# Performance work log

Measured on AMD Instinct MI355X. Metric: run time of the kernel, lower is better.

## Reference

```python
"""Hybrid parallel-branch decoder trunk: DEPTH layers, each with four gated token-mixing branches and a conv-gated MLP.

Per layer (pre-norm residual):
  h = RMSNorm(x)
  one combined input projection h @ W_in, columns partitioned among:
    A  forgetting attention (FoX): softmax(q.k/sqrt(d) + F_t - F_s), F = cumsum(log sigmoid(forget logits)), QK-norm
    B  Griffin recurrent branch: causal conv(4) -> RG-LRU (associative scan) * gelu(gate branch)
    C  stick-breaking attention: A[t,s] = sigmoid(z_ts) * prod_{s<j<t} (1 - sigmoid(z_tj)), strictly causal
    M  cross-attention into 256 memory tokens (4 heads, QK-norm)
    G  four per-channel merge gates
  each branch -> its own (W_i -> D_MODEL) projection; mixed = sum_i sigmoid(G_i) * branch_i
  x += mixed @ W_out
  x += W_down( silu(causal_conv3(RMSNorm(x) @ W_gate)) * (RMSNorm(x) @ W_val) )

Inputs:  x (BATCH, SEQ, D_MODEL) float32, mem (BATCH, 256, D_MODEL) float32, per-layer parameters stacked on a leading DEPTH axis.
Output:  (BATCH, SEQ, D_MODEL).
"""
import jax, jax.numpy as jnp
from jax import lax

D_MODEL = 1024
BATCH = 2
SEQ = 8192
DEPTH = 4

N_MEM = 256
HEAD_DIM = 64
FOX_HEADS = D_MODEL // HEAD_DIM
FOX_W = FOX_HEADS * HEAD_DIM
SB_HEADS = D_MODEL // HEAD_DIM
SB_W = SB_HEADS * HEAD_DIM
LRU_W = D_MODEL
LRU_BLOCKS = D_MODEL // HEAD_DIM
LRU_BW = LRU_W // LRU_BLOCKS
LRU_CONV = 4
LRU_C = 8.0
MEM_HEADS = 4
MEM_HD = D_MODEL // MEM_HEADS
MEM_W = MEM_HEADS * MEM_HD
N_BRANCH = 4
BRANCH_W = D_MODEL
D_FF = ((8 * D_MODEL // 3 + 255) // 256) * 256
FFN_CONV = 3
Q_BLOCK = 128
EPS = 1e-6
N_IN = 3 * FOX_W + FOX_HEADS + 2 * LRU_W + 3 * SB_W + MEM_W + N_BRANCH * D_MODEL


def _column_slices():
    widths = (("fox_q", FOX_W), ("fox_k", FOX_W), ("fox_v", FOX_W), ("fox_f", FOX_HEADS),
              ("lru_x", LRU_W), ("lru_g", LRU_W),
              ("sb_q", SB_W), ("sb_k", SB_W), ("sb_v", SB_W),
              ("mem_q", MEM_W), ("gates", N_BRANCH * D_MODEL))
    out, start = {}, 0
    for name, w in widths:
        out[name] = (start, start + w)
        start += w
    return out


def _rms(x, g):
    x32 = x.astype(jnp.float32)
    y = x32 * lax.rsqrt(jnp.mean(x32 * x32, axis=-1, keepdims=True) + EPS)
    return (y * g.astype(jnp.float32)).astype(x.dtype)


def _causal_dwconv(x, w, b):
    k, s = w.shape[0], x.shape[1]
    xp = jnp.pad(x, ((0, 0), (k - 1, 0), (0, 0)))
    out = b
    for i in range(k):
        out = out + xp[:, i:i + s] * w[i]
    return out


def _heads(t, n):
    b, s, _ = t.shape
    return t.reshape(b, s, n, -1).transpose(0, 2, 1, 3)


def _merge_heads(t):
    b, h, s, d = t.shape
    return t.transpose(0, 2, 1, 3).reshape(b, s, h * d)


def _fox_attention(q, k, v, log_f):
    b, h, s, d = q.shape
    nb = s // Q_BLOCK
    scale = d ** -0.5
    cum_f = jnp.cumsum(log_f, axis=-1)
    q_blk = q.reshape(b, h, nb, Q_BLOCK, d).transpose(2, 0, 1, 3, 4)
    f_blk = cum_f.reshape(b, h, nb, Q_BLOCK).transpose(2, 0, 1, 3)
    k_pos = jnp.arange(s)

    def block(args):
        qi, fi, bi = args
        q_pos = bi * Q_BLOCK + jnp.arange(Q_BLOCK)
        logits = jnp.einsum('bhqd,bhkd->bhqk', qi, k) * scale + (fi[..., :, None] - cum_f[..., None, :])
        logits = jnp.where(k_pos[None, :] <= q_pos[:, None], logits, -jnp.inf)
        p = jax.nn.softmax(logits, axis=-1)
        return jnp.einsum('bhqk,bhkd->bhqd', p, v)

    out = lax.map(block, (q_blk, f_blk, jnp.arange(nb)))
    return out.transpose(1, 2, 0, 3, 4).reshape(b, h, s, d)


def _stick_breaking_attention(q, k, v):
    b, h, s, d = q.shape
    nb = s // Q_BLOCK
    scale = d ** -0.5
    q_blk = q.reshape(b, h, nb, Q_BLOCK, d).transpose(2, 0, 1, 3, 4)
    k_pos = jnp.arange(s)

    def block(args):
        qi, bi = args
        q_pos = bi * Q_BLOCK + jnp.arange(Q_BLOCK)
        causal = k_pos[None, :] < q_pos[:, None]
        z = jnp.einsum('bhqd,bhkd->bhqk', qi, k) * scale
        log_1m_beta = jnp.where(causal, jax.nn.log_sigmoid(-z), 0.0)
        excl = lax.cumsum(log_1m_beta, axis=3, reverse=True) - log_1m_beta
        weights = jnp.where(causal, jnp.exp(jax.nn.log_sigmoid(z) + excl), 0.0)
        return jnp.einsum('bhqk,bhkd->bhqd', weights, v)

    out = lax.map(block, (q_blk, jnp.arange(nb)))
    return out.transpose(1, 2, 0, 3, 4).reshape(b, h, s, d)


def _mem_attention(q, k, v):
    scale = q.shape[-1] ** -0.5
    p = jax.nn.softmax(jnp.einsum('bhsd,bhmd->bhsm', q, k) * scale, axis=-1)
    return jnp.einsum('bhsm,bhmd->bhsd', p, v)


def _rg_lru_branch(x, gate, conv_w, conv_b, w_a, b_a, w_x, b_x, lam):
    b, s, w = x.shape
    xc = _causal_dwconv(x, conv_w, conv_b).astype(jnp.float32)
    xg = xc.reshape(b, s, LRU_BLOCKS, LRU_BW)
    r = jax.nn.sigmoid(jnp.einsum('bsnd,nde->bsne', xg, w_a).reshape(b, s, w) + b_a)
    i = jax.nn.sigmoid(jnp.einsum('bsnd,nde->bsne', xg, w_x).reshape(b, s, w) + b_x)
    log_a = -LRU_C * r * jax.nn.softplus(-lam)
    a = jnp.exp(log_a)
    u = jnp.sqrt(-jnp.expm1(2.0 * log_a)) * (i * xc)

    def combine(c1, c2):
        a1, h1 = c1
        a2, h2 = c2
        return a1 * a2, a2 * h1 + h2

    _, hs = lax.associative_scan(combine, (a, u), axis=1)
    return hs * jax.nn.gelu(gate.astype(jnp.float32))


def setup_inputs(seed: int = 0) -> dict:
    key = jax.random.key(seed)
    ks = jax.random.split(key, 32)
    f32 = jnp.float32

    def nrm(k, shape, scale):
        return jax.random.normal(k, shape, f32) * scale

    def gain(k, shape):
        return 1.0 + 0.02 * jax.random.normal(k, shape, f32)

    res_scale = (2 * DEPTH) ** -0.5
    u = jax.random.uniform(ks[12], (DEPTH, LRU_W), f32, 0.9, 0.999)
    sig = u ** (1.0 / LRU_C)
    lru_lambda = jnp.log(sig) - jnp.log1p(-sig)
    return {
        "x": nrm(ks[0], (BATCH, SEQ, D_MODEL), 1.0),
        "mem": nrm(ks[1], (BATCH, N_MEM, D_MODEL), 1.0),
        "attn_norm_g": gain(ks[2], (DEPTH, D_MODEL)),
        "mem_norm_g": gain(ks[3], (DEPTH, D_MODEL)),
        "w_in": nrm(ks[4], (DEPTH, D_MODEL, N_IN), D_MODEL ** -0.5),
        "b_forget": jax.random.uniform(ks[5], (DEPTH, FOX_HEADS), f32, 2.0, 6.0),
        "fox_q_norm_g": gain(ks[6], (DEPTH, HEAD_DIM)),
        "fox_k_norm_g": gain(ks[7], (DEPTH, HEAD_DIM)),
        "lru_conv_w": nrm(ks[8], (DEPTH, LRU_CONV, LRU_W), LRU_CONV ** -0.5),
        "lru_conv_b": nrm(ks[9], (DEPTH, LRU_W), 0.01),
        "lru_w_a": nrm(ks[10], (DEPTH, LRU_BLOCKS, LRU_BW, LRU_BW), LRU_BW ** -0.5),
        "lru_b_a": nrm(ks[11], (DEPTH, LRU_W), 0.01),
        "lru_w_x": nrm(ks[13], (DEPTH, LRU_BLOCKS, LRU_BW, LRU_BW), LRU_BW ** -0.5),
        "lru_b_x": nrm(ks[14], (DEPTH, LRU_W), 0.01),
        "lru_lambda": lru_lambda,
        "w_mem_kv": nrm(ks[15], (DEPTH, D_MODEL, 2 * MEM_W), D_MODEL ** -0.5),
        "mem_q_norm_g": gain(ks[16], (DEPTH, MEM_HD)),
        "mem_k_norm_g": gain(ks[17], (DEPTH, MEM_HD)),
        "b_gate": nrm(ks[18], (DEPTH, N_BRANCH, D_MODEL), 0.01),
        "w_branch": nrm(ks[19], (DEPTH, N_BRANCH, BRANCH_W, D_MODEL), BRANCH_W ** -0.5),
        "w_out": nrm(ks[20], (DEPTH, D_MODEL, D_MODEL), D_MODEL ** -0.5 * res_scale),
        "ffn_norm_g": gain(ks[21], (DEPTH, D_MODEL)),
        "w_up": nrm(ks[22], (DEPTH, D_MODEL, 2 * D_FF), D_MODEL ** -0.5),
        "ffn_conv_w": nrm(ks[23], (DEPTH, FFN_CONV, D_FF), FFN_CONV ** -0.5),
        "ffn_conv_b": nrm(ks[24], (DEPTH, D_FF), 0.01),
        "w_down": nrm(ks[25], (DEPTH, D_FF, D_MODEL), D_FF ** -0.5 * res_scale),
    }


def reference(x, mem, attn_norm_g, mem_norm_g, w_in, b_forget, fox_q_norm_g, fox_k_norm_g,
              lru_conv_w, lru_conv_b, lru_w_a, lru_b_a, lru_w_x, lru_b_x, lru_lambda,
              w_mem_kv, mem_q_norm_g, mem_k_norm_g, b_gate, w_branch, w_out,
              ffn_norm_g, w_up, ffn_conv_w, ffn_conv_b, w_down):
    f32 = jnp.float32
    cols = _column_slices()
    b, s, _ = x.shape
    for l in range(DEPTH):
        h = _rms(x, attn_norm_g[l])
        w_l = w_in[l]

        def proj(name):
            lo, hi = cols[name]
            return h @ w_l[:, lo:hi]

        fq = _rms(_heads(proj("fox_q"), FOX_HEADS), fox_q_norm_g[l]).astype(f32)
        fk = _rms(_heads(proj("fox_k"), FOX_HEADS), fox_k_norm_g[l]).astype(f32)
        fv = _heads(proj("fox_v"), FOX_HEADS).astype(f32)
        log_f = jax.nn.log_sigmoid(proj("fox_f").astype(f32) + b_forget[l]).transpose(0, 2, 1)
        y_fox = _merge_heads(_fox_attention(fq, fk, fv, log_f))

        y_lru = _rg_lru_branch(proj("lru_x"), proj("lru_g"), lru_conv_w[l], lru_conv_b[l],
                               lru_w_a[l], lru_b_a[l], lru_w_x[l], lru_b_x[l], lru_lambda[l])

        sq = _heads(proj("sb_q"), SB_HEADS).astype(f32)
        sk = _heads(proj("sb_k"), SB_HEADS).astype(f32)
        sv = _heads(proj("sb_v"), SB_HEADS).astype(f32)
        y_sb = _merge_heads(_stick_breaking_attention(sq, sk, sv))

        mem_n = _rms(mem, mem_norm_g[l])
        w_kv = w_mem_kv[l]
        mk = _rms(_heads(mem_n @ w_kv[:, :MEM_W], MEM_HEADS), mem_k_norm_g[l]).astype(f32)
        mv = _heads(mem_n @ w_kv[:, MEM_W:], MEM_HEADS).astype(f32)
        mq = _rms(_heads(proj("mem_q"), MEM_HEADS), mem_q_norm_g[l]).astype(f32)
        y_mem = _merge_heads(_mem_attention(mq, mk, mv))

        branches = jnp.stack([y_fox, y_lru, y_sb, y_mem], axis=2).astype(x.dtype)
        gates = jax.nn.sigmoid(proj("gates").reshape(b, s, N_BRANCH, D_MODEL) + b_gate[l])
        projected = jnp.einsum('bsnc,ncd->bsnd', branches, w_branch[l])
        mixed = jnp.sum(gates * projected, axis=2)
        x = x + mixed @ w_out[l]

        h2 = _rms(x, ffn_norm_g[l])
        w_u = w_up[l]
        gate_pre = _causal_dwconv(h2 @ w_u[:, :D_FF], ffn_conv_w[l], ffn_conv_b[l])
        val = h2 @ w_u[:, D_FF:]
        x = x + (jax.nn.silu(gate_pre) * val) @ w_down[l]
    return x
```

## Files before the change

kernel.hip:

```cpp
#include <hip/hip_runtime.h>
#include <cstdio>
#include <cstdint>
#include <hip/hip_cooperative_groups.h>

typedef unsigned short bf16_t;
constexpr int BATCH = 2, SEQ = 8192, DM = 1024, DEPTH = 4, T = BATCH * SEQ;
constexpr int NMEM = 256, NIN = 13328, DFF = 2816;
constexpr float EPS = 1e-6f;
constexpr float LOG2E = 1.4426950408889634f;
constexpr float C2 = 0.125f * LOG2E;
constexpr float SB_THR = -104.0f;

__device__ __forceinline__ float bf2f(bf16_t b) { return __uint_as_float(((unsigned)b) << 16); }
__device__ __forceinline__ bf16_t f2bf(float f) { unsigned u = __float_as_uint(f); return (bf16_t)((u + 0x7fffu + ((u >> 16) & 1u)) >> 16); }
__device__ __forceinline__ float bfr(float f) { return bf2f(f2bf(f)); }
__device__ __forceinline__ float wave_sum(float v) {
#pragma unroll
    for (int o = 1; o < 64; o <<= 1) v += __shfl_xor(v, o);
    return v;
}
__device__ __forceinline__ float softplusf(float x) { return fmaxf(x, 0.f) + log1pf(__expf(-fabsf(x))); }
__device__ __forceinline__ float logsigmoidf(float x) { return -softplusf(-x); }
__device__ __forceinline__ float sigmoidf_(float x) { return 1.f / (1.f + __expf(-x)); }
__device__ __forceinline__ float gelu_tanh(float x) { const float u = 0.7978845608028654f * (x + 0.044715f * x * x * x); return 0.5f * x * (1.f + tanhf(u)); }
// ... 881 lines not shown
#pragma unroll
                for (int bj = 0; bj < 2; ++bj) { const u32x4 gw = *(const u32x4*)(gp + bj * 128); const f32x4 b0 = *(const f32x4*)(bg + gcol0 + bj * 128), b1 = *(const f32x4*)(bg + gcol0 + bj * 128 + 4);
                    f32x4 v0 = acc[ai][bj][m][0], v1 = acc[ai][bj][m][1];
                    v0[0] *= fast_sigmoid(blo(gw.x) + b0[0]); v0[1] *= fast_sigmoid(bhi(gw.x) + b0[1]); v0[2] *= fast_sigmoid(blo(gw.y) + b0[2]); v0[3] *= fast_sigmoid(bhi(gw.y) + b0[3]);
                    v1[0] *= fast_sigmoid(blo(gw.z) + b1[0]); v1[1] *= fast_sigmoid(bhi(gw.z) + b1[1]); v1[2] *= fast_sigmoid(blo(gw.w) + b1[2]); v1[3] *= fast_sigmoid(bhi(gw.w) + b1[3]);
                    if (i > 0) { v0 += *(const f32x4*)(MIXF + mo + bj * 128); v1 += *(const f32x4*)(MIXF + mo + bj * 128 + 4); }
                    if (i < 3) { *(f32x4*)(MIXF + mo + bj * 128) = v0; *(f32x4*)(MIXF + mo + bj * 128 + 4) = v1; }
                    else { u32x4 w; w.x = pk2(v0[0], v0[1]); w.y = pk2(v0[2], v0[3]); w.z = pk2(v1[0], v1[1]); w.w = pk2(v1[2], v1[3]); *(u32x4*)(MIXED + mo + bj * 128) = w; } }
                asm volatile("" ::: "memory"); }
    } };
struct EpiSexp { static constexpr bool PERM = true, AFTER_DRAIN = false; bf16_t* E; const float* mqss; float* esum; const float* cb;
    __device__ __forceinline__ void operator()(const AccT& acc, const pg8::Unit& u, int wr, int wc, int fr, int fq) const {
        const int row0 = u.pm * 256 + wr * 64 + fr, col0 = u.pn * 256 + wc * 32 + 8 * fq; const float shift = cb[0];
#pragma unroll
        for (int ai = 0; ai < 2; ++ai)
#pragma unroll
            for (int m = 0; m < 4; ++m) { const int row = row0 + ai * 128 + m * 16; const f32x4 p = *(const f32x4*)(mqss + (size_t)row * 16 + u.pn * 4);
                const float sc = rsqrtf(((p[0] + p[1]) + (p[2] + p[3])) * (1.f / 256.f) + EPS) * (1.f / 16.f); bf16_t* rowp = E + (size_t)row * DM + col0; float sum = 0.f;
#pragma unroll
                for (int bj = 0; bj < 2; ++bj) { const f32x4 v0 = acc[ai][bj][m][0], v1 = acc[ai][bj][m][1]; u32x4 w;
                    w.x = pk2(__expf(v0[0] * sc - shift), __expf(v0[1] * sc - shift)); w.y = pk2(__expf(v0[2] * sc - shift), __expf(v0[3] * sc - shift));
                    w.z = pk2(__expf(v1[0] * sc - shift), __expf(v1[1] * sc - shift)); w.w = pk2(__expf(v1[2] * sc - shift), __expf(v1[3] * sc - shift));
                    *(u32x4*)(rowp + bj * 128) = w;
                    sum += (blo(w.x) + bhi(w.x)) + (blo(w.y) + bhi(w.y)) + (blo(w.z) + bhi(w.z)) + (blo(w.w) + bhi(w.w)); }
                sum += __shfl_xor(sum, 16); sum += __shfl_xor(sum, 32); if (fq == 0) esum[(size_t)row * 16 + u.pn * 4 + wc] = sum;
                asm volatile("" ::: "memory"); }
    } };
struct EpiMemPV { static constexpr bool PERM = true, AFTER_DRAIN = false; bf16_t* Y; const float* esum;
    __device__ __forceinline__ void operator()(const AccT& acc, const pg8::Unit& u, int wr, int wc, int fr, int fq) const {
        const int row0 = u.pm * 256 + wr * 64 + fr, col0 = u.pn * 256 + wc * 32 + 8 * fq;
#pragma unroll
        for (int ai = 0; ai < 2; ++ai)
#pragma unroll
            for (int m = 0; m < 4; ++m) { const int row = row0 + ai * 128 + m * 16; const f32x4 p = *(const f32x4*)(esum + (size_t)row * 16 + u.pn * 4);
                const float il = 1.f / ((p[0] + p[1]) + (p[2] + p[3])); bf16_t* rowp = Y + (size_t)row * DM + col0;
#pragma unroll
                for (int bj = 0; bj < 2; ++bj) { const f32x4 v0 = acc[ai][bj][m][0] * il, v1 = acc[ai][bj][m][1] * il; u32x4 w; w.x = pk2(v0[0], v0[1]); w.y = pk2(v0[2], v0[3]); w.z = pk2(v1[0], v1[1]); w.w = pk2(v1[2], v1[3]);
                    *(u32x4*)(rowp + bj * 128) = w; }
                asm volatile("" ::: "memory"); }
    } };

__device__ __forceinline__ void tr_item(const float* __restrict__ W, int ldw, bf16_t* __restrict__ WT, int ldk, int nblk, LAS float* scr, int item, int lane, int ncopies, int cstride) {
    const int kb = item / nblk, nb = item % nblk, k0 = 64 * kb, n0 = 32 * nb;
#pragma unroll
    for (int i = 0; i < 32; ++i) { const int kk = 2 * i + (lane >> 5); scr[kk * 33 + (lane & 31)] = W[(size_t)(k0 + kk) * ldw + n0 + (lane & 31)]; }
    LDS_WAIT(); asm volatile("" ::: "memory");
    const int c = lane & 7;
#pragma unroll
    for (int j = 0; j < 4; ++j) { const int n = (lane >> 3) + 8 * j; const LAS float* s = scr + (8 * c) * 33 + n;
        u32x4 o; o.x = pk2(s[0 * 33], s[1 * 33]); o.y = pk2(s[2 * 33], s[3 * 33]); o.z = pk2(s[4 * 33], s[5 * 33]); o.w = pk2(s[6 * 33], s[7 * 33]);
        for (int cp = 0; cp < ncopies; ++cp) *(u32x4*)(WT + (size_t)(n0 + n) * ldk + k0 + 8 * c + cp * cstride) = o; }
    LDS_WAIT(); asm volatile("" ::: "memory");
}
__device__ __forceinline__ void norm_row(const float* __restrict__ xrow, const float* __restrict__ g, bf16_t* __restrict__ hrow, const LAS float* WfT, bool do_logf, const float* __restrict__ bfg, float* __restrict__ LOGF, int row, int lane) {
    const f32x4* xr = (const f32x4*)xrow; const f32x4* gr = (const f32x4*)g;
    f32x4 v[4]; float ss = 0.f;
#pragma unroll
    for (int j = 0; j < 4; ++j) { v[j] = xr[lane + 64 * j]; ss += (v[j][0] * v[j][0] + v[j][1] * v[j][1]) + (v[j][2] * v[j][2] + v[j][3] * v[j][3]); }
    ss = wave_sum(ss);
    const float rstd = rsqrtf(ss * (1.f / DM) + EPS);
#pragma unroll
    for (int j = 0; j < 4; ++j) { v[j] = v[j] * rstd * gr[lane + 64 * j];
        uint2 o; o.x = pk2(v[j][0], v[j][1]); o.y = pk2(v[j][2], v[j][3]); ((uint2*)hrow)[lane + 64 * j] = o; }
    if (do_logf) {
        float mine = 0.f;
#pragma unroll 4
        for (int h = 0; h < 16; ++h) { float p = 0.f;
#pragma unroll
            for (int j = 0; j < 4; ++j) { const f32x4 w = *(const LAS f32x4*)(WfT + h * 1024 + (lane + 64 * j) * 4); p += (v[j][0] * w[0] + v[j][1] * w[1]) + (v[j][2] * w[2] + v[j][3] * w[3]); }
            p = wave_sum(p); if (lane == h) mine = p; }
        if (lane < 16) { const int b = row / SEQ, t = row % SEQ; LOGF[((size_t)b * 16 + lane) * SEQ + t] = logsigmoidf(mine + bfg[lane]); }
    }
}
__device__ __forceinline__ void headnorm64_row(bf16_t* row, const float* __restrict__ g, float scale, int lane) {
    u32x4* p = (u32x4*)row + lane * 2; u32x4 a = p[0], b = p[1];
    float v[16] = {blo(a.x), bhi(a.x), blo(a.y), bhi(a.y), blo(a.z), bhi(a.z), blo(a.w), bhi(a.w), blo(b.x), bhi(b.x), blo(b.y), bhi(b.y), blo(b.z), bhi(b.z), blo(b.w), bhi(b.w)};
    float ss = 0.f;
#pragma unroll
    for (int i = 0; i < 16; ++i) ss += v[i] * v[i];
    ss += __shfl_xor(ss, 1); ss += __shfl_xor(ss, 2);
    const float rstd = rsqrtf(ss * (1.f / 64.f) + EPS) * scale; const f32x4* gp = (const f32x4*)(g + (lane & 3) * 16);
#pragma unroll
    for (int i = 0; i < 4; ++i) { const f32x4 gg = gp[i]; v[4 * i] *= rstd * gg[0]; v[4 * i + 1] *= rstd * gg[1]; v[4 * i + 2] *= rstd * gg[2]; v[4 * i + 3] *= rstd * gg[3]; }
    a.x = pk2(v[0], v[1]); a.y = pk2(v[2], v[3]); a.z = pk2(v[4], v[5]); a.w = pk2(v[6], v[7]); b.x = pk2(v[8], v[9]); b.y = pk2(v[10], v[11]); b.z = pk2(v[12], v[13]); b.w = pk2(v[14], v[15]);
    p[0] = a; p[1] = b;
}
__device__ __forceinline__ void cumsum_block(const float* __restrict__ src, float* __restrict__ dst, LAS float* part, int tid) {
    const int lane = tid & 63, wave = tid >> 6; const f32x4* s4 = (const f32x4*)(src + tid * 16); float v[16]; float s = 0.f;
#pragma unroll
    for (int i = 0; i < 4; ++i) { const f32x4 x = s4[i]; s += x[0]; v[4 * i] = s; s += x[1]; v[4 * i + 1] = s; s += x[2]; v[4 * i + 2] = s; s += x[3]; v[4 * i + 3] = s; }
    float incl = s;
#pragma unroll
    for (int o = 1; o < 64; o <<= 1) { const float t_ = __shfl_up(incl, o); if (lane >= o) incl += t_; }
    __syncthreads();
    if (lane == 63) part[wave] = incl;
    __syncthreads();
    float off = incl - s;
    for (int w = 0; w < wave; ++w) off += part[w];
    f32x4* d4 = (f32x4*)(dst + tid * 16);
#pragma unroll
    for (int i = 0; i < 4; ++i) d4[i] = (f32x4){off + v[4 * i], off + v[4 * i + 1], off + v[4 * i + 2], off + v[4 * i + 3]};
}

__device__ __forceinline__ float neg_expm1_small(float x) {
    const float p = -x * (1.f + x * (0.5f + x * (0.16666667f + x * (0.041666668f + x * (0.0083333338f + x * 0.0013888889f)))));
    return x > -0.25f ? p : 1.f - __expf(x);
}
constexpr int LRU_XCB = 0, LRU_WT = 9216, LRU_R = LRU_WT + 18432, LRU_SEG = LRU_R + 33792;
template <bool FINAL> __device__ __forceinline__ void lru_load(int it, int n, const bf16_t* __restrict__ LX, const bf16_t* __restrict__ LG, float (&xw)[11], float (&gl)[8], int tid) {
    const int b = it >> 11, c = (it >> 4) & 127, e = tid & 63, tg = tid >> 6, ch = n * 64 + e, t0 = c * 64 + tg * 8;
#pragma unroll
    for (int j = 0; j < 11; ++j) { const int t = t0 + j - 3; xw[j] = t >= 0 ? bf2f(LX[((size_t)b * SEQ + t) * DM + ch]) : 0.f; }
    if (FINAL) {
#pragma unroll
        for (int j = 0; j < 8; ++j) gl[j] = bf2f(LG[((size_t)b * SEQ + t0 + j) * DM + ch]); }
}
template <bool FINAL> __device__ __forceinline__ void lru_item(int b, int c, int n, const float (&xw)[11], const float (&gl)[8], bf16_t* __restrict__ YL,
        const float w0, const float w1, const float w2, const float w3, const float bc, const float bA, const float bX,
        const float spl, float* APROD, float* HEND, LAS unsigned char* lds, int tid, int par) {
    const int e = tid & 63, tg = tid >> 6, ch = n * 64 + e, lane = e, wv = tg;
    LAS float* R = (LAS float*)(lds + LRU_R);
    LAS float* segP = (LAS float*)(lds + LRU_SEG);
    LAS float* segH = segP + 512, *carP = segH + 512 + par * 1024, *carH = carP + 512;
    const int t0 = c * 64 + tg * 8; const size_t row0 = (size_t)b * SEQ + t0;
// ... 115 lines not shown
    for (int r = 0; r < 16; ++r) { const int q = (r & 3) + 8 * (r >> 2) + 4 * hi; Ow[(size_t)q * DM + r32] = f2bf(o0[r]); Ow[(size_t)q * DM + 32 + r32] = f2bf(o1[r]); }
}

#ifndef DBG_NOLOGF
#define DBG_NOLOGF 0
#endif
#ifndef EN_FOX
#define EN_FOX 1
#endif
#ifndef EN_SB
#define EN_SB 1
#endif
#ifndef EN_LRU
#define EN_LRU 1
#endif
#ifndef EN_GEMM
#define EN_GEMM 1
#endif
#ifndef EN_THIN
#define EN_THIN 1
#endif
enum { SUB_CONV = 1, SUB_NORM = 2, SUB_HEADNORM = 4, SUB_CUMSUM = 8, SUB_LRU = 16, SUB_SB = 32, SUB_MEM = 64, SUB_FOX = 128, SUB_ALL = 255 };
constexpr int N_PRO = 3, N_PER_LAYER = 10, N_PHASES = N_PRO + DEPTH * N_PER_LAYER;
struct MArgs { Ptrs P; int ph_lo, ph_hi, sub, pad; };

__global__ void __launch_bounds__(MEGA_THREADS, 2) mega(MArgs a) {
    extern __shared__ __attribute__((aligned(16))) unsigned char lds_raw[];
    LAS unsigned char* lds = (LAS unsigned char*)lds_raw;
    cg::grid_group grid = cg::this_grid();
    { volatile LAS unsigned* st0 = (volatile LAS unsigned*)(lds + XB_LDS_OFF); if (threadIdx.x == 0) { st0[0] = 0u; st0[1] = 0u; } __syncthreads();
      if (a.ph_hi - a.ph_lo > 2) (void)xcd_barrier_post((unsigned*)(a.P.ws + WS_BAR), st0); }
    for (int ph = a.ph_lo; ph < a.ph_hi; ++ph) {
    int tid = threadIdx.x; asm volatile("" : "+v"(tid));
    const int lane = tid & 63, wave = __builtin_amdgcn_readfirstlane(tid >> 6);
    int zs = 0; asm volatile("" : "+s"(zs));
    const int G = gridDim.x + zs, bx = blockIdx.x + zs, sub = a.sub + zs, vcu = (G % 8 == 0) ? (bx % 8) * (G / 8) + bx / 8 : bx;
    const int gw = vcu * NWV + wave, NGW = G * NWV;
    unsigned char* ws = a.P.ws + zs; const float* const* in = a.P.in + zs; float* out = a.P.out + zs;
    bf16_t* H = (bf16_t*)(ws + WS_H); bf16_t* PROJ = (bf16_t*)(ws + WS_PROJ); bf16_t* GATES = (bf16_t*)(ws + WS_GATES); bf16_t* Eb = (bf16_t*)(ws + WS_E);
    bf16_t *FQ = PROJ, *FK = PROJ + (size_t)T * DM, *FV = PROJ + 2 * (size_t)T * DM, *LX = PROJ + 3 * (size_t)T * DM, *LG = PROJ + 4 * (size_t)T * DM, *SQ = PROJ + 5 * (size_t)T * DM,
           *SK = PROJ + 6 * (size_t)T * DM, *SV = PROJ + 7 * (size_t)T * DM, *MQ = PROJ + 8 * (size_t)T * DM;
    bf16_t* YL = (bf16_t*)(ws + WS_YL);
    float *LOGF = (float*)(ws + WS_LOGF), *FB = (float*)(ws + WS_FB), *MQSS = (float*)(ws + WS_MQSS), *ESUM = (float*)(ws + WS_ESUM), *CB = (float*)(ws + WS_CB);
    bf16_t* MEMN = (bf16_t*)(ws + WS_MEMN); float* MEMRAW = (float*)(ws + WS_MEMRAW); bf16_t *MK = (bf16_t*)(ws + WS_MK), *MVT = (bf16_t*)(ws + WS_MVT);
    float *APROD = (float*)(ws + WS_LRU), *HEND = APROD + (size_t)BATCH * 128 * DM;
    bf16_t* WKVT = (bf16_t*)(ws + WS_WKVT);
    bf16_t *WIN_T = (bf16_t*)(ws + WS_WT + WT_IN), *WBR_T = (bf16_t*)(ws + WS_WT + WT_BR), *WOUT_T = (bf16_t*)(ws + WS_WT + WT_OUT), *WUP_T = (bf16_t*)(ws + WS_WT + WT_UP), *WDN_T = (bf16_t*)(ws + WS_WT + WT_DN);
    bf16_t *GV = (bf16_t*)(ws + WS_GV), *ACT = (bf16_t*)(ws + WS_ACT);

        if (ph < N_PRO) {
            if (ph == 0) {
                LAS float* scr = (LAS float*)(lds + wave * 8448);
                for (int it = gw; it < 4 * 1024; it += NGW) { const int l = it >> 10; tr_item(in[15] + (size_t)l * DM * 2048, 2048, WKVT + (size_t)l * 2048 * DM, DM, 64, scr, it & 1023, lane, 1, 0); }
                for (int m = gw; m < 4 * 512; m += NGW) { const int l = m >> 9, r = m & 511; norm_row(in[1] + (size_t)r * DM, in[3] + l * DM, MEMN + (size_t)m * DM, (const LAS float*)lds, false, nullptr, nullptr, 0, lane); }
            } else if (ph == 1) {
                LocOrder<LocMemKV> S; S.so.init(4 * 512, 2048, G, bx); S.loc = LocMemKV{(const char*)MEMN, (const char*)WKVT};
                if (EN_GEMM) pg8::gemm_phase<EpiF32, LocOrder<LocMemKV>, true, true>(lds, pg8::Gemm{DM, DM, DM}, S, EpiF32{MEMRAW, 2048, 0});
            } else {
                for (int m = gw; m < 4 * 512; m += NGW) { const int l = m >> 9, r = m & 511, b = r >> 8, mi = r & 255; const float* raw = MEMRAW + (size_t)m * 2048;
                    const f32x4 gk = *(const f32x4*)(in[17] + l * 256 + lane * 4), gq = *(const f32x4*)(in[16] + l * 256 + lane * 4); const f32x4 gg = gk * gq;
#pragma unroll
                    for (int h = 0; h < 4; ++h) { const f32x4 k = *(const f32x4*)(raw + h * 256 + lane * 4); const float ss = wave_sum((k[0] * k[0] + k[1] * k[1]) + (k[2] * k[2] + k[3] * k[3]));
                        const float rstd = rsqrtf(ss * (1.f / 256.f) + EPS); uint2 o; o.x = pk2(k[0] * rstd * gg[0], k[1] * rstd * gg[1]); o.y = pk2(k[2] * rstd * gg[2], k[3] * rstd * gg[3]);
                        *(uint2*)(MK + ((size_t)l * 512 + (size_t)b * 256 + mi) * DM + h * 256 + lane * 4) = o;
                        const f32x4 v = *(const f32x4*)(raw + 1024 + h * 256 + lane * 4); bf16_t* vt = MVT + (size_t)l * 512 * DM + (((size_t)b * 4 + h) * 256 + lane * 4) * 256 + mi;
                        vt[0] = f2bf(v[0]); vt[256] = f2bf(v[1]); vt[512] = f2bf(v[2]); vt[768] = f2bf(v[3]); }
                    if (r == 0) { float mx = fmaxf(fmaxf(fabsf(gg[0]), fabsf(gg[1])), fmaxf(fabsf(gg[2]), fabsf(gg[3])));
#pragma unroll
                        for (int o = 1; o < 64; o <<= 1) mx = fmaxf(mx, __shfl_xor(mx, o));
                        if (lane == 0) CB[l] = 16.f * mx; } }
            }
        } else {
            const int l = (ph - N_PRO) / N_PER_LAYER, sp = (ph - N_PRO) % N_PER_LAYER;
            const float* xcur = l == 0 ? in[0] : out;
            if (sp == 0) {
                if (sub & SUB_NORM) { LAS float* WfT = (LAS float*)lds; const float* wf = in[4] + (size_t)l * DM * NIN + 3072;
                    for (int i = tid; i < 16 * 1024; i += MEGA_THREADS) { const int k = i >> 4, h = i & 15; WfT[h * 1024 + k] = wf[(size_t)k * NIN + h]; } }
                __syncthreads();
                if (sub & SUB_CONV) { LAS float* scr = (LAS float*)(lds + 65536 + wave * 8448);
                    const float* win = in[4] + (size_t)l * DM * NIN;
                    for (int it = gw; it < 13440; it += NGW) { int r = it;
                        if (r < 1536) { tr_item(win, NIN, WIN_T, DM, 96, scr, r, lane, 1, 0); continue; } r -= 1536;
                        if (r < 5120) { tr_item(win + 3088, NIN, WIN_T + (size_t)3072 * DM, DM, 320, scr, r, lane, 1, 0); continue; } r -= 5120;
                        if (r < 2048) { const int i = r >> 9; tr_item(in[19] + ((size_t)l * 4 + i) * DM * DM, DM, WBR_T + (size_t)i * DM * DM, DM, 32, scr, r & 511, lane, 1, 0); continue; } r -= 2048;
                        if (r < 512) { tr_item(in[20] + (size_t)l * DM * DM, DM, WOUT_T, DM, 32, scr, r, lane, 1, 0); continue; } r -= 512;
                        if (r < 2816) { tr_item(in[22] + (size_t)l * DM * 2 * DFF, 2 * DFF, WUP_T, DM, 176, scr, r, lane, 1, 0); continue; } r -= 2816;
                        tr_item(in[25] + (size_t)l * DFF * DM, DM, WDN_T, DFF, 32, scr, r, lane, 1, 0); } }
                if (sub & SUB_NORM) for (int m = gw; m < T; m += NGW) norm_row(xcur + (size_t)m * DM, in[2] + l * DM, H + (size_t)m * DM, (const LAS float*)lds, !DBG_NOLOGF, in[5] + l * 16, LOGF, m, lane);
            } else if (sp == 1) {
                LocOrder<LocStd> S; S.so.init(T, 13312, G, bx); S.loc = LocStd{(const char*)H, (const char*)WIN_T, 256 * 1024 * 2, 256 * 1024 * 2};
                if (EN_GEMM) pg8::gemm_phase<EpiProj, LocOrder<LocStd>, true, true>(lds, pg8::Gemm{DM, DM, DM}, S, EpiProj{PROJ, GATES, MQSS});
            } else if (sp == 2) {
                if (sub & SUB_HEADNORM) { for (int m = gw; m < 2 * T; m += NGW) { if (m < T) headnorm64_row(FQ + (size_t)m * DM, in[6] + l * 64, C2, lane); else headnorm64_row(FK + (size_t)(m - T) * DM, in[7] + l * 64, 1.f, lane); } }
                if ((sub & SUB_CUMSUM) && bx < 32) cumsum_block(LOGF + (size_t)bx * SEQ, FB + (size_t)bx * SEQ, (LAS float*)lds, tid);
                __syncthreads();
                if (EN_LRU && (sub & SUB_LRU)) lru_pass<false>(l, bx, G, in, LX, LG, YL, APROD, HEND, lds, tid);
                if (EN_SB && (sub & SUB_SB)) for (int k = 0; k < 4; ++k) { const int bh = vcu >> 3, qb = (vcu & 7) * 4 + k; sb_wave(bh >> 4, bh & 15, qb * 256 + wave * 32, SQ, SK, SV, H, lds + wave * 4096, lane); }
                __syncthreads();
                if (sub & SUB_MEM) { LocOrder<LocMemS> S; S.so.init(T, 1024, G, bx); S.loc = LocMemS{(const char*)MQ, (const char*)(MK + (size_t)l * 512 * DM)};
                    if (EN_GEMM) pg8::gemm_phase<EpiSexp, LocOrder<LocMemS>, true, true>(lds, pg8::Gemm{DM, DM, 256 + zs}, S, EpiSexp{Eb, MQSS, ESUM, CB + l}); }
            } else if (sp == 3) {
                if (EN_FOX && (sub & SUB_FOX)) {
                    float gqm = fabsf(in[6][l * 64 + lane]), gkm = fabsf(in[7][l * 64 + lane]);
#pragma unroll
                    for (int o = 1; o < 64; o <<= 1) { gqm = fmaxf(gqm, __shfl_xor(gqm, o)); gkm = fmaxf(gkm, __shfl_xor(gkm, o)); }
                    const float thr = -(160.f + 2.f * C2 * 64.f * gqm * gkm);
                    const attn_body::AttnTensors AT{(const attn_body::bf16*)FQ, (const attn_body::bf16*)FK, (const attn_body::bf16*)FV, (attn_body::bf16*)SV, FB, thr, 0};
                    attn_body::QueueOrder S; S.ctr = (unsigned*)(ws + WS_QCTR) + (l * 8) * 64; S.xl = bx & 7; S.slot = (volatile LAS int*)(lds + XB_LDS_OFF + 16);
                    attn_body::attn_phase<attn_body::QueueOrder, 20>((char*)lds_raw, AT, S); }
                __syncthreads();
                if (EN_LRU && (sub & SUB_LRU)) lru_pass<true>(l, bx, G, in, LX, LG, YL, APROD, HEND, lds, tid);
                if (sub & SUB_MEM) { LocOrder<LocMemPV> S; S.so.init(T, 1024, G, bx); S.loc = LocMemPV{(const char*)Eb, (const char*)(MVT + (size_t)l * 512 * DM)};
                    if (EN_GEMM) pg8::gemm_phase<EpiMemPV, LocOrder<LocMemPV>, true, true>(lds, pg8::Gemm{DM, 256, 256 + zs}, S, EpiMemPV{MQ, ESUM}); }
            } else if (sp == 4) {
                BranchSched S; S.vcu = vcu; S.loc = LocBranch{(const char*)SV, (const char*)YL, (const char*)H, (const char*)MQ, (const char*)WBR_T};
                if (EN_GEMM) pg8::gemm_phase<EpiBranch, BranchSched, true, true>(lds, pg8::Gemm{DM, DM, DM}, S, EpiBranch{GATES, in[18] + (size_t)l * 4 * DM, (float*)(ws + WS_MIXF), (bf16_t*)(ws + WS_MIXED)});
            } else if (sp == 5) {
                LocOrder<LocStd> S; S.so.init(T, DM, G, bx); S.loc = LocStd{(const char*)(ws + WS_MIXED), (const char*)WOUT_T, 256 * 1024 * 2, 256 * 1024 * 2};
                if (EN_GEMM) pg8::gemm_phase<EpiResid, LocOrder<LocStd>, true, true>(lds, pg8::Gemm{DM, DM, DM}, S, EpiResid{xcur, out});
            } else if (sp == 6) {
                for (int m = gw; m < T; m += NGW) norm_row(out + (size_t)m * DM, in[21] + l * DM, H + (size_t)m * DM, (const LAS float*)lds, false, nullptr, nullptr, m, lane);
            } else if (sp == 7) {
                LocOrder<LocStd> S; S.so.init(T, 2 * DFF, G, bx); S.loc = LocStd{(const char*)H, (const char*)WUP_T, 256 * 1024 * 2, 256 * 1024 * 2};
                if (EN_GEMM) pg8::gemm_phase<EpiBf16P, LocOrder<LocStd>, true, true>(lds, pg8::Gemm{DM, DM, DM}, S, EpiBf16P{GV, 2 * DFF, 0});
            } else if (sp == 8) {
                const float* cw = in[23] + (size_t)l * 3 * DFF; const float* cbv = in[24] + l * DFF;
                for (int i = bx * MEGA_THREADS + tid; i < T * (DFF / 8); i += G * MEGA_THREADS) { const int r = i / (DFF / 8), c = (i % (DFF / 8)) * 8, t = r % SEQ;
                    const bf16_t* gp = GV + (size_t)r * 2 * DFF + c; const u32x4 z4 = {0u, 0u, 0u, 0u};
                    const u32x4 g0 = *(const u32x4*)gp, g1 = t >= 1 ? *(const u32x4*)(gp - 2 * DFF) : z4, g2 = t >= 2 ? *(const u32x4*)(gp - 4 * DFF) : z4, vv = *(const u32x4*)(gp + DFF);
                    const f32x4 wa0 = *(const f32x4*)(cw + c), wa1 = *(const f32x4*)(cw + c + 4), wb0 = *(const f32x4*)(cw + DFF + c), wb1 = *(const f32x4*)(cw + DFF + c + 4), wc0 = *(const f32x4*)(cw + 2 * DFF + c), wc1 = *(const f32x4*)(cw + 2 * DFF + c + 4);
                    const f32x4 bb0 = *(const f32x4*)(cbv + c), bb1 = *(const f32x4*)(cbv + c + 4);
#define ACT1(G0, G1, G2, VV, W0, W1, W2, BB) ({ const float pre_ = (BB) + (W2) * (G0) + (W1) * (G1) + (W0) * (G2); pre_ * fast_sigmoid(pre_) * (VV); })
                    u32x4 o;
                    o.x = pk2(ACT1(blo(g0.x), blo(g1.x), blo(g2.x), blo(vv.x), wa0[0], wb0[0], wc0[0], bb0[0]), ACT1(bhi(g0.x), bhi(g1.x), bhi(g2.x), bhi(vv.x), wa0[1], wb0[1], wc0[1], bb0[1]));
                    o.y = pk2(ACT1(blo(g0.y), blo(g1.y), blo(g2.y), blo(vv.y), wa0[2], wb0[2], wc0[2], bb0[2]), ACT1(bhi(g0.y), bhi(g1.y), bhi(g2.y), bhi(vv.y), wa0[3], wb0[3], wc0[3], bb0[3]));
                    o.z = pk2(ACT1(blo(g0.z), blo(g1.z), blo(g2.z), blo(vv.z), wa1[0], wb1[0], wc1[0], bb1[0]), ACT1(bhi(g0.z), bhi(g1.z), bhi(g2.z), bhi(vv.z), wa1[1], wb1[1], wc1[1], bb1[1]));
                    o.w = pk2(ACT1(blo(g0.w), blo(g1.w), blo(g2.w), blo(vv.w), wa1[2], wb1[2], wc1[2], bb1[2]), ACT1(bhi(g0.w), bhi(g1.w), bhi(g2.w), bhi(vv.w), wa1[3], wb1[3], wc1[3], bb1[3]));
#undef ACT1
                    *(u32x4*)(ACT + (size_t)r * DFF + c) = o; }
            } else {
                LocOrder<LocStd> S; S.so.init(T, DM, G, bx); S.loc = LocStd{(const char*)ACT, (const char*)WDN_T, 256 * DFF * 2, 256 * DFF * 2};
                if (EN_GEMM) pg8::gemm_phase<EpiResid, LocOrder<LocStd>, true, true>(lds, pg8::Gemm{DFF, DFF, DFF}, S, EpiResid{out, out});
            }
        }
        if (ph + 1 < a.ph_hi) {
            if (ph == a.ph_lo) grid.sync();
            else { XcdBarrier xb; xb.bar = (unsigned*)(ws + WS_BAR); xb.x = xb_xcc_id(); xb.st = (volatile LAS unsigned*)(lds + XB_LDS_OFF); xcd_barrier(xb); }
        }
    }
}
enum { C_PRO = 1, C_NORM = 2, C_WIN = 4, C_HN = 8, C_LRU = 16, C_SB = 32, C_MEM = 64, C_FOX = 128, C_BR = 256, C_WOUT = 512, C_NORM2 = 1024, C_UP = 2048, C_ACT = 4096, C_DOWN = 8192, C_ONE = 16384 };
#ifndef CFG
#define CFG 32767
#endif
#ifndef REPEAT_SP
#define REPEAT_SP (-1)
#define REPEAT_N 0
#define REPEAT_SUB 0
#endif
static int g_grid = 0;
static void launch_mega(const Ptrs& P, int lo, int hi, int sub, hipStream_t st, bool coop) {
    MArgs a{}; a.P = P; a.ph_lo = lo; a.ph_hi = hi; a.sub = sub; a.pad = 0;
    if (coop) { void* args[] = {&a}; const hipError_t e = hipLaunchCooperativeKernel((const void*)mega, dim3(g_grid), dim3(MEGA_THREADS), args, MEGA_LDS, st);
        if (e != hipSuccess) fprintf(stderr, "cooperative launch failed: %s (grid %d)\n", hipGetErrorString(e), g_grid); }
    else { hipLaunchKernelGGL(mega, dim3(g_grid), dim3(MEGA_THREADS), MEGA_LDS, st, a);
        if (REPEAT_N > 0 && hi == lo + 1 && lo >= N_PRO && (lo - N_PRO) % N_PER_LAYER == (REPEAT_SP)) { a.sub = (REPEAT_SUB); for (int r = 0; r < (REPEAT_N); ++r) hipLaunchKernelGGL(mega, dim3(g_grid), dim3(MEGA_THREADS), MEGA_LDS, st, a); } }
}
static void run_hybrid(const Ptrs& P, hipStream_t st) {
    unsigned char* ws = P.ws;
    bf16_t* H = (bf16_t*)(ws + WS_H);
    bf16_t* PR[9]; for (int i = 0; i < 9; ++i) PR[i] = (bf16_t*)(ws + WS_PROJ + i * SZ_ACT);
    bf16_t *FQ = PR[0], *FK = PR[1], *FV = PR[2], *LX = PR[3], *LG = PR[4], *SQ = PR[5], *SK = PR[6], *SV = PR[7], *MQ = PR[8];
    bf16_t* GATES = (bf16_t*)(ws + WS_GATES);
    bf16_t *YL = (bf16_t*)(ws + WS_YL), *YS = (bf16_t*)(ws + WS_YS), *YM = (bf16_t*)(ws + WS_YM), *YF = (bf16_t*)(ws + WS_YF);
    float *LOGF = (float*)(ws + WS_LOGF), *FB = (float*)(ws + WS_FB);
    bf16_t* MEMN = (bf16_t*)(ws + WS_MEMN); float* MEMRAW = (float*)(ws + WS_MEMRAW);
    bf16_t *MK = (bf16_t*)(ws + WS_MK), *MVT = (bf16_t*)(ws + WS_MVT);
    bf16_t *GV = (bf16_t*)(ws + WS_GV), *ACT = (bf16_t*)(ws + WS_ACT);
    const float* const* in = P.in;
    const int cfg = CFG;
    const bool anygemm = cfg & (C_WIN | C_BR | C_WOUT | C_UP | C_DOWN);
    if (cfg & C_PRO) { for (int p = 0; p < 3; ++p) launch_mega(P, p, p + 1, SUB_ALL, st, false); }
    else for (int l = 0; l < DEPTH; ++l) {
        n_rmsnorm<<<512 / 4, 256, 0, st>>>(in[1], in[3] + l * DM, MEMN + (size_t)l * 512 * DM, nullptr, nullptr, nullptr, 512);
        n_gemm<EStoreF32><<<dim3(2048 / 64, 512 / 64), 256, 0, st>>>(MEMN + (size_t)l * 512 * DM, in[15] + (size_t)l * DM * 2048, DM, 2048, DM, 0x7fffffff, EStoreF32{MEMRAW + (size_t)l * 512 * 2048, 2048, 0});
        n_memkv_post<<<512, 256, 0, st>>>(MEMRAW + (size_t)l * 512 * 2048, in[17] + l * 256, in[16] + l * 256, MK + (size_t)l * 512 * DM, MVT + (size_t)l * 512 * DM);
    }
    for (int l = 0; l < DEPTH; ++l) {
        const int p0 = N_PRO + l * N_PER_LAYER;
        const float* xcur = l == 0 ? in[0] : P.out;
        const float* win = in[4] + (size_t)l * DM * NIN;
        if (DBG_NOLOGF) n_rmsnorm<<<T / 4, 256, 0, st>>>(xcur, in[2] + l * DM, H, win + 3072, in[5] + l * 16, LOGF, T);
// ... 49 lines not shown
```

Baseline: 7.807 ms.

## Prefetch norm rows, batch logf reductions, and reuse conv history across rows

The RMSNorm row loops now prefetch the next row's x vector into registers while the current row is normalized. The 16 per-head forget-logit dot products are reduced with one butterfly transpose-reduce instead of 16 separate full-wave reductions. The FFN conv-activation phase now handles 8 consecutive rows per thread and carries the two previous gate values in registers, which removes the redundant reloads of neighbouring rows. The trade-off is higher register pressure and fewer parallel work items in the activation phase.

After: 7.601 ms. 2.6% less time.

```diff
diff --git a/kernel.hip b/kernel.hip
--- a/kernel.hip
+++ b/kernel.hip
@@ -957,24 +957,49 @@
         for (int cp = 0; cp < ncopies; ++cp) *(u32x4*)(WT + (size_t)(n0 + n) * ldk + k0 + 8 * c + cp * cstride) = o; }
     LDS_WAIT(); asm volatile("" ::: "memory");
 }
-__device__ __forceinline__ void norm_row(const float* __restrict__ xrow, const float* __restrict__ g, bf16_t* __restrict__ hrow, const LAS float* WfT, bool do_logf, const float* __restrict__ bfg, float* __restrict__ LOGF, int row, int lane) {
-    const f32x4* xr = (const f32x4*)xrow; const f32x4* gr = (const f32x4*)g;
-    f32x4 v[4]; float ss = 0.f;
-#pragma unroll
-    for (int j = 0; j < 4; ++j) { v[j] = xr[lane + 64 * j]; ss += (v[j][0] * v[j][0] + v[j][1] * v[j][1]) + (v[j][2] * v[j][2] + v[j][3] * v[j][3]); }
+__device__ __forceinline__ void norm_row(f32x4 (&v)[4], const float* __restrict__ g, bf16_t* __restrict__ hrow, const LAS float* WfT, bool do_logf, const float* __restrict__ bfg, float* __restrict__ LOGF, int row, int lane) {
+    const f32x4* gr = (const f32x4*)g; float ss = 0.f;
+#pragma unroll
+    for (int j = 0; j < 4; ++j) ss += (v[j][0] * v[j][0] + v[j][1] * v[j][1]) + (v[j][2] * v[j][2] + v[j][3] * v[j][3]);
     ss = wave_sum(ss);
     const float rstd = rsqrtf(ss * (1.f / DM) + EPS);
 #pragma unroll
     for (int j = 0; j < 4; ++j) { v[j] = v[j] * rstd * gr[lane + 64 * j];
         uint2 o; o.x = pk2(v[j][0], v[j][1]); o.y = pk2(v[j][2], v[j][3]); ((uint2*)hrow)[lane + 64 * j] = o; }
     if (do_logf) {
-        float mine = 0.f;
-#pragma unroll 4
-        for (int h = 0; h < 16; ++h) { float p = 0.f;
-#pragma unroll
-            for (int j = 0; j < 4; ++j) { const f32x4 w = *(const LAS f32x4*)(WfT + h * 1024 + (lane + 64 * j) * 4); p += (v[j][0] * w[0] + v[j][1] * w[1]) + (v[j][2] * w[2] + v[j][3] * w[3]); }
-            p = wave_sum(p); if (lane == h) mine = p; }
-        if (lane < 16) { const int b = row / SEQ, t = row % SEQ; LOGF[((size_t)b * 16 + lane) * SEQ + t] = logsigmoidf(mine + bfg[lane]); }
+        float p[16];
+#pragma unroll
+        for (int h = 0; h < 16; ++h) { float a = 0.f;
+#pragma unroll
+            for (int j = 0; j < 4; ++j) { const f32x4 w = *(const LAS f32x4*)(WfT + h * 1024 + (lane + 64 * j) * 4); a += (v[j][0] * w[0] + v[j][1] * w[1]) + (v[j][2] * w[2] + v[j][3] * w[3]); }
+            p[h] = a; if ((h & 3) == 3) __builtin_amdgcn_sched_barrier(0); }
+        const bool b5 = lane & 32, b4 = lane & 16, b3 = lane & 8, b2 = lane & 4;
+        float q8[8], q4[4], q2[2];
+#pragma unroll
+        for (int i = 0; i < 8; ++i) { const float send = b5 ? p[i] : p[i + 8], keep = b5 ? p[i + 8] : p[i]; q8[i] = keep + __shfl_xor(send, 32); }
+#pragma unroll
+        for (int i = 0; i < 4; ++i) { const float send = b4 ? q8[i] : q8[i + 4], keep = b4 ? q8[i + 4] : q8[i]; q4[i] = keep + __shfl_xor(send, 16); }
+#pragma unroll
+        for (int i = 0; i < 2; ++i) { const float send = b3 ? q4[i] : q4[i + 2], keep = b3 ? q4[i + 2] : q4[i]; q2[i] = keep + __shfl_xor(send, 8); }
+        float q1 = (b2 ? q2[1] : q2[0]) + __shfl_xor(b2 ? q2[0] : q2[1], 4);
+        q1 += __shfl_xor(q1, 2); q1 += __shfl_xor(q1, 1);
+        const int h = (b5 ? 8 : 0) + (b4 ? 4 : 0) + (b3 ? 2 : 0) + (b2 ? 1 : 0);
+        if ((lane & 3) == 0) { const int b = row / SEQ, t = row % SEQ; LOGF[((size_t)b * 16 + h) * SEQ + t] = logsigmoidf(q1 + bfg[h]); }
+    }
+}
+__device__ __forceinline__ void norm_rows(const float* __restrict__ x, int nrows, int gw, int NGW, const float* __restrict__ g, bf16_t* __restrict__ H, const LAS float* WfT, bool do_logf, const float* __restrict__ bfg, float* __restrict__ LOGF, int lane) {
+    f32x4 nx[4];
+    if (gw < nrows) {
+#pragma unroll
+        for (int j = 0; j < 4; ++j) nx[j] = ((const f32x4*)(x + (size_t)gw * DM))[lane + 64 * j]; }
+    for (int m = gw; m < nrows; m += NGW) {
+        f32x4 v[4];
+#pragma unroll
+        for (int j = 0; j < 4; ++j) v[j] = nx[j];
+        if (m + NGW < nrows) {
+#pragma unroll
+            for (int j = 0; j < 4; ++j) nx[j] = ((const f32x4*)(x + (size_t)(m + NGW) * DM))[lane + 64 * j]; }
+        norm_row(v, g, H + (size_t)m * DM, WfT, do_logf, bfg, LOGF, m, lane);
     }
 }
 __device__ __forceinline__ void headnorm64_row(bf16_t* row, const float* __restrict__ g, float scale, int lane) {
@@ -1196,7 +1221,7 @@
             if (ph == 0) {
                 LAS float* scr = (LAS float*)(lds + wave * 8448);
                 for (int it = gw; it < 4 * 1024; it += NGW) { const int l = it >> 10; tr_item(in[15] + (size_t)l * DM * 2048, 2048, WKVT + (size_t)l * 2048 * DM, DM, 64, scr, it & 1023, lane, 1, 0); }
-                for (int m = gw; m < 4 * 512; m += NGW) { const int l = m >> 9, r = m & 511; norm_row(in[1] + (size_t)r * DM, in[3] + l * DM, MEMN + (size_t)m * DM, (const LAS float*)lds, false, nullptr, nullptr, 0, lane); }
+                for (int l = 0; l < 4; ++l) norm_rows(in[1], 512, gw, NGW, in[3] + l * DM, MEMN + (size_t)l * 512 * DM, (const LAS float*)lds, false, nullptr, nullptr, lane);
             } else if (ph == 1) {
                 LocOrder<LocMemKV> S; S.so.init(4 * 512, 2048, G, bx); S.loc = LocMemKV{(const char*)MEMN, (const char*)WKVT};
                 if (EN_GEMM) pg8::gemm_phase<EpiF32, LocOrder<LocMemKV>, true, true>(lds, pg8::Gemm{DM, DM, DM}, S, EpiF32{MEMRAW, 2048, 0});
@@ -1230,7 +1255,7 @@
                         if (r < 512) { tr_item(in[20] + (size_t)l * DM * DM, DM, WOUT_T, DM, 32, scr, r, lane, 1, 0); continue; } r -= 512;
                         if (r < 2816) { tr_item(in[22] + (size_t)l * DM * 2 * DFF, 2 * DFF, WUP_T, DM, 176, scr, r, lane, 1, 0); continue; } r -= 2816;
                         tr_item(in[25] + (size_t)l * DFF * DM, DM, WDN_T, DFF, 32, scr, r, lane, 1, 0); } }
-                if (sub & SUB_NORM) for (int m = gw; m < T; m += NGW) norm_row(xcur + (size_t)m * DM, in[2] + l * DM, H + (size_t)m * DM, (const LAS float*)lds, !DBG_NOLOGF, in[5] + l * 16, LOGF, m, lane);
+                if (sub & SUB_NORM) norm_rows(xcur, T, gw, NGW, in[2] + l * DM, H, (const LAS float*)lds, !DBG_NOLOGF, in[5] + l * 16, LOGF, lane);
             } else if (sp == 1) {
                 LocOrder<LocStd> S; S.so.init(T, 13312, G, bx); S.loc = LocStd{(const char*)H, (const char*)WIN_T, 256 * 1024 * 2, 256 * 1024 * 2};
                 if (EN_GEMM) pg8::gemm_phase<EpiProj, LocOrder<LocStd>, true, true>(lds, pg8::Gemm{DM, DM, DM}, S, EpiProj{PROJ, GATES, MQSS});
@@ -1263,25 +1288,30 @@
                 LocOrder<LocStd> S; S.so.init(T, DM, G, bx); S.loc = LocStd{(const char*)(ws + WS_MIXED), (const char*)WOUT_T, 256 * 1024 * 2, 256 * 1024 * 2};
                 if (EN_GEMM) pg8::gemm_phase<EpiResid, LocOrder<LocStd>, true, true>(lds, pg8::Gemm{DM, DM, DM}, S, EpiResid{xcur, out});
             } else if (sp == 6) {
-                for (int m = gw; m < T; m += NGW) norm_row(out + (size_t)m * DM, in[21] + l * DM, H + (size_t)m * DM, (const LAS float*)lds, false, nullptr, nullptr, m, lane);
+                norm_rows(out, T, gw, NGW, in[21] + l * DM, H, (const LAS float*)lds, false, nullptr, nullptr, lane);
             } else if (sp == 7) {
                 LocOrder<LocStd> S; S.so.init(T, 2 * DFF, G, bx); S.loc = LocStd{(const char*)H, (const char*)WUP_T, 256 * 1024 * 2, 256 * 1024 * 2};
                 if (EN_GEMM) pg8::gemm_phase<EpiBf16P, LocOrder<LocStd>, true, true>(lds, pg8::Gemm{DM, DM, DM}, S, EpiBf16P{GV, 2 * DFF, 0});
             } else if (sp == 8) {
                 const float* cw = in[23] + (size_t)l * 3 * DFF; const float* cbv = in[24] + l * DFF;
-                for (int i = bx * MEGA_THREADS + tid; i < T * (DFF / 8); i += G * MEGA_THREADS) { const int r = i / (DFF / 8), c = (i % (DFF / 8)) * 8, t = r % SEQ;
-                    const bf16_t* gp = GV + (size_t)r * 2 * DFF + c; const u32x4 z4 = {0u, 0u, 0u, 0u};
-                    const u32x4 g0 = *(const u32x4*)gp, g1 = t >= 1 ? *(const u32x4*)(gp - 2 * DFF) : z4, g2 = t >= 2 ? *(const u32x4*)(gp - 4 * DFF) : z4, vv = *(const u32x4*)(gp + DFF);
+                for (int i = bx * MEGA_THREADS + tid; i < (T / 8) * (DFF / 8); i += G * MEGA_THREADS) { const int r0 = (i / (DFF / 8)) * 8, c = (i % (DFF / 8)) * 8, t0 = r0 % SEQ;
+                    const bf16_t* gp = GV + (size_t)r0 * 2 * DFF + c; const u32x4 z4 = {0u, 0u, 0u, 0u};
                     const f32x4 wa0 = *(const f32x4*)(cw + c), wa1 = *(const f32x4*)(cw + c + 4), wb0 = *(const f32x4*)(cw + DFF + c), wb1 = *(const f32x4*)(cw + DFF + c + 4), wc0 = *(const f32x4*)(cw + 2 * DFF + c), wc1 = *(const f32x4*)(cw + 2 * DFF + c + 4);
                     const f32x4 bb0 = *(const f32x4*)(cbv + c), bb1 = *(const f32x4*)(cbv + c + 4);
+                    u32x4 g2 = t0 >= 2 ? *(const u32x4*)(gp - 4 * DFF) : z4, g1 = t0 >= 1 ? *(const u32x4*)(gp - 2 * DFF) : z4;
+                    u32x4 gg[8], vv[8];
+#pragma unroll
+                    for (int j = 0; j < 8; ++j) { gg[j] = *(const u32x4*)(gp + (size_t)j * 2 * DFF); vv[j] = *(const u32x4*)(gp + (size_t)j * 2 * DFF + DFF); }
 #define ACT1(G0, G1, G2, VV, W0, W1, W2, BB) ({ const float pre_ = (BB) + (W2) * (G0) + (W1) * (G1) + (W0) * (G2); pre_ * fast_sigmoid(pre_) * (VV); })
-                    u32x4 o;
-                    o.x = pk2(ACT1(blo(g0.x), blo(g1.x), blo(g2.x), blo(vv.x), wa0[0], wb0[0], wc0[0], bb0[0]), ACT1(bhi(g0.x), bhi(g1.x), bhi(g2.x), bhi(vv.x), wa0[1], wb0[1], wc0[1], bb0[1]));
-                    o.y = pk2(ACT1(blo(g0.y), blo(g1.y), blo(g2.y), blo(vv.y), wa0[2], wb0[2], wc0[2], bb0[2]), ACT1(bhi(g0.y), bhi(g1.y), bhi(g2.y), bhi(vv.y), wa0[3], wb0[3], wc0[3], bb0[3]));
-                    o.z = pk2(ACT1(blo(g0.z), blo(g1.z), blo(g2.z), blo(vv.z), wa1[0], wb1[0], wc1[0], bb1[0]), ACT1(bhi(g0.z), bhi(g1.z), bhi(g2.z), bhi(vv.z), wa1[1], wb1[1], wc1[1], bb1[1]));
-                    o.w = pk2(ACT1(blo(g0.w), blo(g1.w), blo(g2.w), blo(vv.w), wa1[2], wb1[2], wc1[2], bb1[2]), ACT1(bhi(g0.w), bhi(g1.w), bhi(g2.w), bhi(vv.w), wa1[3], wb1[3], wc1[3], bb1[3]));
+#pragma unroll
+                    for (int j = 0; j < 8; ++j) { const u32x4 g0 = gg[j], v_ = vv[j]; u32x4 o;
+                        o.x = pk2(ACT1(blo(g0.x), blo(g1.x), blo(g2.x), blo(v_.x), wa0[0], wb0[0], wc0[0], bb0[0]), ACT1(bhi(g0.x), bhi(g1.x), bhi(g2.x), bhi(v_.x), wa0[1], wb0[1], wc0[1], bb0[1]));
+                        o.y = pk2(ACT1(blo(g0.y), blo(g1.y), blo(g2.y), blo(v_.y), wa0[2], wb0[2], wc0[2], bb0[2]), ACT1(bhi(g0.y), bhi(g1.y), bhi(g2.y), bhi(v_.y), wa0[3], wb0[3], wc0[3], bb0[3]));
+                        o.z = pk2(ACT1(blo(g0.z), blo(g1.z), blo(g2.z), blo(v_.z), wa1[0], wb1[0], wc1[0], bb1[0]), ACT1(bhi(g0.z), bhi(g1.z), bhi(g2.z), bhi(v_.z), wa1[1], wb1[1], wc1[1], bb1[1]));
+                        o.w = pk2(ACT1(blo(g0.w), blo(g1.w), blo(g2.w), blo(v_.w), wa1[2], wb1[2], wc1[2], bb1[2]), ACT1(bhi(g0.w), bhi(g1.w), bhi(g2.w), bhi(v_.w), wa1[3], wb1[3], wc1[3], bb1[3]));
+                        *(u32x4*)(ACT + (size_t)(r0 + j) * DFF + c) = o; g2 = g1; g1 = g0; }
 #undef ACT1
-                    *(u32x4*)(ACT + (size_t)r * DFF + c) = o; }
+                }
             } else {
                 LocOrder<LocStd> S; S.so.init(T, DM, G, bx); S.loc = LocStd{(const char*)ACT, (const char*)WDN_T, 256 * DFF * 2, 256 * DFF * 2};
                 if (EN_GEMM) pg8::gemm_phase<EpiResid, LocOrder<LocStd>, true, true>(lds, pg8::Gemm{DFF, DFF, DFF}, S, EpiResid{out, out});
```
